# Optimization experiments

Measured on AMD Instinct MI355X. Metric: run time of the kernel, lower is better.

Reference implementation:

```python
"""Two-layer hybrid streaming encoder trunk, one inference step serving two request groups that share all weights.

Each layer:
  x += W_out( concat[ RG-LRU group (512), short gated conv group (256), chunked spatial-gating MLP group (256) ] )
       where all groups read slices of ONE combined input projection of RMSNorm(x)
  x += CrossAttn_4heads( RMSNorm(x), memory K/V )
  x += ConvFFN( RMSNorm(x) )   (gated MLP, causal depthwise conv width 3 on the gate branch)
Final RMSNorm.

Inputs:
  x_prompt (BATCH, SEQ, D_MODEL), x_sample (DEC_BATCH, DEC_SEQ, D_MODEL), mem_prompt (BATCH, 256, D_MODEL)
  cache_mem_k, cache_mem_v (DEPTH, DEC_BATCH, 256, 4, 256)
  state_conv_a (DEPTH, DEC_BATCH, 3, 512)     last 3 pre-conv rows of the RG-LRU branch
  state_h_a    (DEPTH, DEC_BATCH, 512)        RG-LRU hidden state
  state_conv_b (DEPTH, DEC_BATCH, 2, 256)     last 2 rows of C*(W_in x) of the short-conv mixer
  state_conv_ffn (DEPTH, DEC_BATCH, 2, D_FF)  last 2 up-projected gate rows of the ConvFFN
  followed by the weights.
Output tuple:
  (y_prompt (BATCH, SEQ, D_MODEL), y_sample (DEC_BATCH, DEC_SEQ, D_MODEL),
   new_conv_a_prompt (DEPTH, BATCH, 3, 512), new_h_a_prompt (DEPTH, BATCH, 512),
   new_conv_b_prompt (DEPTH, BATCH, 2, 256), new_conv_ffn_prompt (DEPTH, BATCH, 2, D_FF),
   new_mem_k_prompt, new_mem_v_prompt (DEPTH, BATCH, 256, 4, 256),
   new_conv_a_sample (DEPTH, DEC_BATCH, 3, 512), new_h_a_sample (DEPTH, DEC_BATCH, 512),
   new_conv_b_sample (DEPTH, DEC_BATCH, 2, 256), new_conv_ffn_sample (DEPTH, DEC_BATCH, 2, D_FF),
   new_v_chunk_sample (DEPTH, DEC_BATCH, DEC_SEQ, 256))
"""
import jax, jax.numpy as jnp
from jax import lax

D_MODEL = 1024
BATCH = 8
SEQ = 4096
DEPTH = 2
DEC_BATCH = 8
DEC_SEQ = 32

D_MIX = D_MODEL
A_WIDTH = D_MIX // 2
A_HEADS = 8
A_HD = A_WIDTH // A_HEADS
A_CONV = 4
RG_C = 8.0
B_WIDTH = D_MIX // 4
B_CONV = 3
C_WIDTH = D_MIX // 4
C_HEADS = 4
C_HD = C_WIDTH // C_HEADS
MLP_CHUNK = 128
N_MEM = 256
X_HEADS = 4
X_HD = D_MODEL // X_HEADS
D_FF = ((8 * D_MODEL // 3 + 127) // 128) * 128
FFN_CONV = 3
EPS = 1e-6
IN_COLS = 2 * A_WIDTH + 3 * B_WIDTH + 2 * C_WIDTH
SPLITS = (A_WIDTH, 2 * A_WIDTH, 2 * A_WIDTH + B_WIDTH, 2 * A_WIDTH + 2 * B_WIDTH,
          2 * A_WIDTH + 3 * B_WIDTH, 2 * A_WIDTH + 3 * B_WIDTH + C_WIDTH)


def rms_norm(x, g):
    x32 = x.astype(jnp.float32)
    y = x32 * lax.rsqrt(jnp.mean(x32 * x32, axis=-1, keepdims=True) + EPS)
    return (y * g.astype(jnp.float32)).astype(x.dtype)


def group_rms_norm(x, g):
    bsz, t, _ = x.shape
    xg = x.reshape(bsz, t, C_HEADS, C_HD).astype(jnp.float32)
    y = xg * lax.rsqrt(jnp.mean(xg * xg, axis=-1, keepdims=True) + EPS)
    return (y.reshape(bsz, t, C_WIDTH) * g.astype(jnp.float32)).astype(x.dtype)


def causal_dwconv(x, prev, w):
    width = w.shape[0]
    t = x.shape[1]
    xp = jnp.concatenate([prev.astype(x.dtype), x], axis=1)
    y = xp[:, 0:t] * w[0]
    for k in range(1, width):
        y = y + xp[:, k:k + t] * w[k]
    return y, xp[:, t:]


def rg_lru(x, h0, w_r, b_r, w_i, b_i, lam):
    bsz, t, _ = x.shape
    f32 = jnp.float32
    x32 = x.astype(f32)
    xh = x32.reshape(bsz, t, A_HEADS, A_HD)
    r = jax.nn.sigmoid(jnp.einsum('bthi,hij->bthj', xh, w_r.astype(f32)).reshape(bsz, t, A_WIDTH) + b_r.astype(f32))
    gi = jax.nn.sigmoid(jnp.einsum('bthi,hij->bthj', xh, w_i.astype(f32)).reshape(bsz, t, A_WIDTH) + b_i.astype(f32))
    log_a = -RG_C * r * jax.nn.softplus(-lam.astype(f32))
    a = jnp.exp(log_a)
    b = jnp.sqrt(-jnp.expm1(2.0 * log_a)) * (gi * x32)
    b = b.at[:, 0].add(a[:, 0] * h0.astype(f32))

    def combine(left, right):
        a_l, b_l = left
        a_r, b_rr = right
        return a_l * a_r, a_r * b_l + b_rr

    _, h = lax.associative_scan(combine, (a, b), axis=1)
    return h.astype(x.dtype), h[:, -1].astype(x.dtype)


def chunk_spatial_gate(u, v, w_s, b_s):
    bsz, t, _ = v.shape
    L = min(t, MLP_CHUNK)
    n = t // L
    mask = jnp.tril(jnp.ones((L, L), dtype=bool))
    w = jnp.where(mask, w_s[:, :L, :L], 0)
    vc = v.reshape(bsz, n, L, C_HEADS, C_HD)
    bias = jnp.transpose(b_s[:, :L])[None, None, :, :, None]
    mixed = jnp.einsum('hts,bnshc->bnthc', w, vc) + bias
    return u * mixed.reshape(bsz, t, C_WIDTH)


def memory_kv(mem, w_k, w_v):
    bsz, m, _ = mem.shape
    k = (mem @ w_k).reshape(bsz, m, X_HEADS, X_HD)
    v = (mem @ w_v).reshape(bsz, m, X_HEADS, X_HD)
    return k, v


def cross_attend(xn, k, v, w_q, w_o):
    bsz, t, _ = xn.shape
    f32 = jnp.float32
    q = (xn @ w_q).reshape(bsz, t, X_HEADS, X_HD)
    s = jnp.einsum('bthd,bmhd->bhtm', q.astype(f32), k.astype(f32)) * (X_HD ** -0.5)
    p = jax.nn.softmax(s, axis=-1)
    o = jnp.einsum('bhtm,bmhd->bthd', p, v.astype(f32)).astype(xn.dtype)
    return o.reshape(bsz, t, D_MODEL) @ w_o


def trunk_layer(x, mem_k, mem_v, conv_a_prev, h_prev, conv_b_prev, ffn_prev, lp):
    xn = rms_norm(x, lp['g_mix'])
    z = xn @ lp['w_in']
    xa, ga, xb, gb, gc, uc, vc = jnp.split(z, SPLITS, axis=-1)
    xa, conv_a_new = causal_dwconv(xa, conv_a_prev, lp['conv_a_w'])
    xa = xa + lp['conv_a_b']
    ha, h_new = rg_lru(xa, h_prev, lp['w_rg'], lp['b_rg'], lp['w_ig'], lp['b_ig'], lp['lam'])
    y_a = jax.nn.gelu(ga) * ha
    zb, conv_b_new = causal_dwconv(gc * xb, conv_b_prev, lp['conv_b_w'])
    y_b = gb * zb
    uc = jax.nn.gelu(uc)
    vc = group_rms_norm(jax.nn.gelu(vc), lp['g_v'])
    y_c = chunk_spatial_gate(uc, vc, lp['w_s'], lp['b_s'])
    x = x + jnp.concatenate([y_a, y_b, y_c], axis=-1) @ lp['w_out']
    x = x + cross_attend(rms_norm(x, lp['g_x']), mem_k, mem_v, lp['w_q'], lp['w_o'])
    gu = rms_norm(x, lp['g_ffn']) @ lp['w_up']
    g, u = jnp.split(gu, 2, axis=-1)
    g, ffn_new = causal_dwconv(g, ffn_prev, lp['conv_f_w'])
    x = x + (jax.nn.silu(g) * u) @ lp['w_down']
    return x, conv_a_new, h_new, conv_b_new, ffn_new, vc


def setup_inputs(seed: int = 0) -> dict:
    key = jax.random.key(seed)
    ks = iter(jax.random.split(key, 40))

    def nrm(shape, scale):
        return jax.random.normal(next(ks), shape, jnp.float32) * scale

    def gain(shape):
        return 1.0 + nrm(shape, 0.05)

    u = jax.random.uniform(next(ks), (DEPTH, A_WIDTH), jnp.float32, minval=0.9, maxval=0.999)
    a_base = u ** (1.0 / RG_C)
    lam = jnp.log(a_base) - jnp.log1p(-a_base)
    return {
        "x_prompt": nrm((BATCH, SEQ, D_MODEL), 1.0),
        "x_sample": nrm((DEC_BATCH, DEC_SEQ, D_MODEL), 1.0),
        "mem_prompt": nrm((BATCH, N_MEM, D_MODEL), 1.0),
        "cache_mem_k": nrm((DEPTH, DEC_BATCH, N_MEM, X_HEADS, X_HD), 1.0),
        "cache_mem_v": nrm((DEPTH, DEC_BATCH, N_MEM, X_HEADS, X_HD), 1.0),
        "state_conv_a": nrm((DEPTH, DEC_BATCH, A_CONV - 1, A_WIDTH), 1.0),
        "state_h_a": nrm((DEPTH, DEC_BATCH, A_WIDTH), 0.5),
        "state_conv_b": nrm((DEPTH, DEC_BATCH, B_CONV - 1, B_WIDTH), 1.0),
        "state_conv_ffn": nrm((DEPTH, DEC_BATCH, FFN_CONV - 1, D_FF), 1.0),
        "g_mix": gain((DEPTH, D_MODEL)),
        "w_in": nrm((DEPTH, D_MODEL, IN_COLS), D_MODEL ** -0.5),
        "conv_a_w": nrm((DEPTH, A_CONV, A_WIDTH), A_CONV ** -0.5),
        "conv_a_b": nrm((DEPTH, A_WIDTH), 0.02),
        "w_rg": nrm((DEPTH, A_HEADS, A_HD, A_HD), A_HD ** -0.5),
        "b_rg": nrm((DEPTH, A_WIDTH), 0.02),
        "w_ig": nrm((DEPTH, A_HEADS, A_HD, A_HD), A_HD ** -0.5),
        "b_ig": nrm((DEPTH, A_WIDTH), 0.02),
        "lam": lam,
        "conv_b_w": nrm((DEPTH, B_CONV, B_WIDTH), B_CONV ** -0.5),
        "g_v": gain((DEPTH, C_WIDTH)),
        "w_s": nrm((DEPTH, C_HEADS, MLP_CHUNK, MLP_CHUNK), 0.5 * MLP_CHUNK ** -0.5),
        "b_s": 1.0 + nrm((DEPTH, C_HEADS, MLP_CHUNK), 0.1),
        "w_out": nrm((DEPTH, D_MIX, D_MODEL), D_MIX ** -0.5),
        "g_x": gain((DEPTH, D_MODEL)),
        "w_q": nrm((DEPTH, D_MODEL, D_MODEL), D_MODEL ** -0.5),
        "w_k": nrm((DEPTH, D_MODEL, D_MODEL), D_MODEL ** -0.5),
        "w_v": nrm((DEPTH, D_MODEL, D_MODEL), D_MODEL ** -0.5),
        "w_o": nrm((DEPTH, D_MODEL, D_MODEL), D_MODEL ** -0.5),
        "g_ffn": gain((DEPTH, D_MODEL)),
        "w_up": nrm((DEPTH, D_MODEL, 2 * D_FF), D_MODEL ** -0.5),
        "conv_f_w": nrm((DEPTH, FFN_CONV, D_FF), FFN_CONV ** -0.5),
        "w_down": nrm((DEPTH, D_FF, D_MODEL), D_FF ** -0.5),
        "g_final": gain((D_MODEL,)),
    }


def reference(x_prompt, x_sample, mem_prompt, cache_mem_k, cache_mem_v, state_conv_a, state_h_a,
              state_conv_b, state_conv_ffn, g_mix, w_in, conv_a_w, conv_a_b, w_rg, b_rg, w_ig, b_ig,
              lam, conv_b_w, g_v, w_s, b_s, w_out, g_x, w_q, w_k, w_v, w_o, g_ffn, w_up, conv_f_w,
              w_down, g_final):
    bp = x_prompt.shape[0]
    xp, xs = x_prompt, x_sample
    p_ca, p_h, p_cb, p_cf, p_mk, p_mv = [], [], [], [], [], []
    s_ca, s_h, s_cb, s_cf, s_vc = [], [], [], [], []
    for l in range(DEPTH):
        lp = dict(g_mix=g_mix[l], w_in=w_in[l], conv_a_w=conv_a_w[l], conv_a_b=conv_a_b[l],
                  w_rg=w_rg[l], b_rg=b_rg[l], w_ig=w_ig[l], b_ig=b_ig[l], lam=lam[l],
                  conv_b_w=conv_b_w[l], g_v=g_v[l], w_s=w_s[l], b_s=b_s[l], w_out=w_out[l],
                  g_x=g_x[l], w_q=w_q[l], w_o=w_o[l], g_ffn=g_ffn[l], w_up=w_up[l],
                  conv_f_w=conv_f_w[l], w_down=w_down[l])
        mk, mv = memory_kv(mem_prompt, w_k[l], w_v[l])
        dt = xp.dtype
        xp, ca, hh, cb, cf, _ = trunk_layer(
            xp, mk, mv,
            jnp.zeros((bp, A_CONV - 1, A_WIDTH), dt), jnp.zeros((bp, A_WIDTH), dt),
            jnp.zeros((bp, B_CONV - 1, B_WIDTH), dt), jnp.zeros((bp, FFN_CONV - 1, D_FF), dt), lp)
        p_ca.append(ca); p_h.append(hh); p_cb.append(cb); p_cf.append(cf); p_mk.append(mk); p_mv.append(mv)
        xs, ca2, hh2, cb2, cf2, vc2 = trunk_layer(
            xs, cache_mem_k[l], cache_mem_v[l], state_conv_a[l], state_h_a[l],
            state_conv_b[l], state_conv_ffn[l], lp)
        s_ca.append(ca2); s_h.append(hh2); s_cb.append(cb2); s_cf.append(cf2); s_vc.append(vc2)
    y_prompt = rms_norm(xp, g_final)
    y_sample = rms_norm(xs, g_final)
    return (y_prompt, y_sample,
            jnp.stack(p_ca), jnp.stack(p_h), jnp.stack(p_cb), jnp.stack(p_cf), jnp.stack(p_mk), jnp.stack(p_mv),
            jnp.stack(s_ca), jnp.stack(s_h), jnp.stack(s_cb), jnp.stack(s_cf), jnp.stack(s_vc))
```

## Files before the change

### kernel.hip

```cpp
#include <hip/hip_runtime.h>
#include <hip/hip_cooperative_groups.h>
#include <cstdio>
#include <cstdint>
namespace cg = cooperative_groups;
#ifndef PROBE
#define PROBE 0
#endif

#define LAS __attribute__((address_space(3)))
typedef unsigned short bf16_t;
typedef short bf16x8 __attribute__((ext_vector_type(8)));
typedef float f32x4 __attribute__((ext_vector_type(4)));
typedef float f32x2 __attribute__((ext_vector_type(2)));
typedef unsigned u32x4 __attribute__((ext_vector_type(4)));
typedef unsigned u32x2 __attribute__((ext_vector_type(2)));

constexpr int D = 1024, BP = 8, SEQ = 4096, BS = 8, TS = 32, DEPTH = 2;
constexpr int MP = BP * SEQ, MS = BS * TS, MT = MP + MS;
constexpr int INC = 2304, DFF = 2816, NMEM = 256, AW = 512, BW = 256, CW = 256;
constexpr int Z_XA = 0, Z_GA = 512, Z_XB = 1024, Z_GB = 1280, Z_GC = 1536, Z_UC = 1792, Z_VC = 2048;
constexpr float EPS = 1e-6f;
constexpr int NWAVES = 8, NTHREADS = 512;

constexpr size_t O_YP = 0, O_YS = O_YP + (size_t)MP * D, O_CAP = O_YS + (size_t)MS * D, O_HAP = O_CAP + DEPTH * BP * 3 * AW,
                 O_CBP = O_HAP + DEPTH * BP * AW, O_CFP = O_CBP + DEPTH * BP * 2 * BW, O_MKP = O_CFP + DEPTH * BP * 2 * DFF,
                 O_MVP = O_MKP + (size_t)DEPTH * BP * NMEM * D, O_CAS = O_MVP + (size_t)DEPTH * BP * NMEM * D, O_HAS = O_CAS + DEPTH * BS * 3 * AW,
                 O_CBS = O_HAS + DEPTH * BS * AW, O_CFS = O_CBS + DEPTH * BS * 2 * BW, O_VCS = O_CFS + DEPTH * BS * 2 * DFF,
                 O_END = O_VCS + DEPTH * BS * TS * CW;

constexpr size_t MiB = 1u << 20;
constexpr size_t WS_WIN = 0, WS_WOUT = 5 * MiB, WS_WQ = 7 * MiB, WS_WK = 9 * MiB, WS_WV = 11 * MiB, WS_WO = 13 * MiB, WS_WUP = 15 * MiB, WS_WDN = 26 * MiB;
constexpr size_t WS_MEMB = 32 * MiB, WS_KBP = 36 * MiB, WS_VTP = 40 * MiB, WS_KBS = 44 * MiB, WS_VTS = 48 * MiB, WS_WST = 52 * MiB, WS_GT = WS_WST + 131072, WS_AGG = 53 * MiB, WS_SS = 54 * MiB + 256 * 1024, WS_BAR = 55 * MiB + 512 * 1024;
constexpr size_t WS_XN = 56 * MiB, WS_BIG = 121 * MiB;
constexpr size_t B_Z = WS_BIG, B_HLOC = WS_BIG + 146 * MiB, B_PCUM = WS_BIG + 211 * MiB, B_Y = WS_BIG + 276 * MiB;
constexpr size_t B_Q = WS_BIG, B_P = WS_BIG + 65 * MiB, B_O = WS_BIG + 130 * MiB, B_PS = WS_BIG + 195 * MiB;
constexpr size_t B_GU = WS_BIG;
constexpr size_t B_GUS = WS_BIG + 200 * MiB;
constexpr size_t B_SBG = WS_BIG + 204 * MiB, B_SBU = WS_BIG + 207 * MiB, B_SBL = WS_BIG + 210 * MiB;
constexpr size_t WS_END = WS_BIG + (size_t)MT * 2 * DFF * 2;
constexpr size_t WS_SSP = 476 * MiB;
static_assert(WS_END <= WS_SSP && WS_SSP + (size_t)7 * MT * 64 <= 512 * MiB, "workspace");
static_assert(WS_XN + (size_t)MT * D * 2 <= WS_BIG, "xn");
constexpr size_t WS_SSS = WS_SSP + (((size_t)7 * MT * 16 + 4095) / 4096) * 4096;
static_assert(WS_SSS + 7 * 256 * 32 * 4 <= 480 * MiB, "sss");
constexpr size_t WSEL1 = 480 * MiB, KSEL1 = 418 * MiB;
static_assert(WS_WDN + (size_t)D * DFF * 2 + WSEL1 <= 512 * MiB && WS_KBS + KSEL1 >= WS_BIG + 341 * MiB && WS_GT + 131072 + KSEL1 <= WS_SSP, "second buffer set");

constexpr int LDS_RING = 131072, LDS_EX = LDS_RING, LDS_MISC = LDS_EX + 8192, LDS_BYTES = 147456;

enum { I_XP = 0, I_XS, I_MEM, I_CK, I_CV, I_SCA, I_SHA, I_SCB, I_SCF, I_GMIX, I_WIN, I_CAW, I_CAB, I_WRG, I_BRG, I_WIG, I_BIG, I_LAM, I_CBW, I_GV, I_WS, I_BSS,
       I_WOUT, I_GX, I_WQ, I_WK, I_WV, I_WO, I_GFFN, I_WUP, I_CFW, I_WDN, I_GFIN, N_IN };

struct Args { const float* in[N_IN]; float* out; unsigned char* ws; };

__device__ __forceinline__ unsigned f2bf(float f) { unsigned u = __builtin_bit_cast(unsigned, f); return (u + 0x7fffu + ((u >> 16) & 1u)) >> 16; }
__device__ __forceinline__ unsigned pk2(float lo, float hi) { return f2bf(lo) | (f2bf(hi) << 16); }
__device__ __forceinline__ float bf2f(unsigned v) { return __builtin_bit_cast(float, v << 16); }
__device__ __forceinline__ float bflo(unsigned w) { return __builtin_bit_cast(float, w << 16); }
__device__ __forceinline__ float bfhi(unsigned w) { return __builtin_bit_cast(float, w & 0xffff0000u); }
__device__ __forceinline__ unsigned cvt_pk_bf16(float lo, float hi) { unsigned r; asm volatile("v_cvt_pk_bf16_f32 %0, %1, %2" : "=v"(r) : "v"(lo), "v"(hi)); return r; }
__device__ __forceinline__ float fexp(float x) { return __builtin_amdgcn_exp2f(x * 1.4426950408889634f); }
__device__ __forceinline__ float sigm(float x) { return __builtin_amdgcn_rcpf(1.0f + fexp(-x)); }
__device__ __forceinline__ float gelu_t(float x) { const float u = 0.7978845608028654f * (x + 0.044715f * x * x * x); return x * sigm(2.0f * u); }
__device__ __forceinline__ float silu(float x) { return x * sigm(x); }
__device__ __forceinline__ float shx(float v, int m, int lane) { return __builtin_bit_cast(float, __builtin_amdgcn_ds_bpermute((lane ^ m) << 2, __builtin_bit_cast(int, v))); }
__device__ __forceinline__ float wave_sum(float v, int lane) {
#pragma unroll
    for (int o = 1; o < 64; o <<= 1) v += shx(v, o, lane);
    return v;
}
#define LDS_WAIT() asm volatile("s_waitcnt lgkmcnt(0)" ::: "memory")
__device__ __forceinline__ float ss_rstd(f32x4 p) { return 1.0f / sqrtf(((p[0] + p[1]) + (p[2] + p[3])) * (1.f / 1024.f) + 1e-6f); }
__device__ __forceinline__ int opaque_tid(int wave_s) { int l; asm volatile("v_mbcnt_lo_u32_b32 %0, -1, 0\n\tv_mbcnt_hi_u32_b32 %0, -1, %0" : "=v"(l)); return wave_s * 64 + l; }

namespace pg8 {
constexpr int BM = 256, BK = 64, HALF = 128, HTB = HALF * BK * 2, NXCD = 8, WGM = 8;
__device__ __forceinline__ int lds_byte(int r, int c) { const int st = (r >> 4) * 2 + (c >> 5), rr = r & 15, cc = c & 31, ob = rr * 64 + cc * 2; return st * 1024 + (ob ^ (((ob >> 9) & 1) << 5)); }
__device__ __forceinline__ void stage_rc(int b, int& R, int& C) { const int st = b / 1024, sb = b % 1024, swz = sb ^ (((sb >> 9) & 1) << 5); R = (st >> 1) * 16 + swz / 64; C = (st & 1) * 32 + (swz % 64) / 2; }
__device__ __forceinline__ int perm32(int rho) { const int n = rho >> 4, i = rho & 15; return 8 * (i >> 2) + 4 * n + (i & 3); }

struct Unit { int pm, pn; };
struct Gemm { const bf16_t* A; const bf16_t* Bt; int lda, ldb, K; };

struct GSched {
    int nM, nN, nwg, G, c, mode;
    size_t aPm, aPn, bPn, bPm; int bShift;
    __device__ __forceinline__ void init(int nM_, int nN_, int G_, int c_) { nM = nM_; nN = nN_; nwg = nM * nN; G = G_; c = c_; mode = 0; aPm = 0; aPn = 0; bPn = 0; bPm = 0; bShift = 0; }
    __device__ __forceinline__ bool next(int i, Unit& u) const {
        const long L = (long)i * G + c; if (L >= nwg) return false;
        int wgid = (int)L; { const int q = nwg / NXCD, r = nwg % NXCD, xcd = wgid % NXCD, off = wgid / NXCD; wgid = (xcd < r ? xcd * (q + 1) : r * (q + 1) + (xcd - r) * q) + off; }
        const int nig = WGM * nN, gid = wgid / nig, fm = gid * WGM, gsz = (nM - fm) < WGM ? (nM - fm) : WGM;
        u.pm = fm + ((wgid % nig) % gsz); u.pn = (wgid % nig) / gsz; return true;
    }
    __device__ __forceinline__ size_t offA(const Unit& u) const { return mode == 1 ? (size_t)(u.pn & 3) * 512 : (mode == 2 ? (size_t)(u.pn & 3) * 4096 + (size_t)(u.pn >> 2) * 512 : (size_t)u.pm * aPm + (size_t)u.pn * aPn); }
    __device__ __forceinline__ size_t offB(const Unit& u) const { return mode == 1 ? (size_t)(u.pn >> 2) * (256 * 1024 * 2) + (size_t)(u.pn & 3) * 512 : (mode == 2 ? (size_t)(u.pn & 3) * (256 * 2048 * 2) + (size_t)(u.pn >> 2) * 512 : (size_t)u.pn * bPn + (size_t)(u.pm >> bShift) * bPm); }
};

struct EpiBf16 {
    static constexpr bool PERM = true;
    bf16_t* O; int ldc; float scale; const float* ss; int smp;
    __device__ __forceinline__ void operator()(f32x4 (&acc)[2][2][4][2], const Unit& u, int wr, int wc, int fr, int fq, LAS unsigned char*) const {
        asm volatile("" : "+v"(fr), "+v"(fq)); asm volatile("" : "+s"(wr), "+s"(wc));
        const int row0 = u.pm * BM + wr * 64 + fr, col0 = (smp ? (u.pn & 3) : u.pn) * BM + wc * 32 + 8 * fq;
        f32x4 rs[2][4];
#pragma unroll
        for (int ai = 0; ai < 2; ++ai)
#pragma unroll
            for (int m = 0; m < 4; ++m) rs[ai][m] = ss ? *(const f32x4*)(ss + (size_t)(row0 + ai * HALF + m * 16) * 4) : (f32x4){0.f, 0.f, 0.f, 0.f};
#pragma unroll
// ... 359 lines not shown
    __syncthreads();
}


struct SG2 { const bf16_t* A; const bf16_t* Bt; int lda, ldb, K, N; bf16_t* O; int ldc; float scale; int mode; float* ssp; };
__device__ __forceinline__ float sq8(bf16x8 a) { float q = 0.f;
#pragma unroll
    for (int i = 0; i < 8; ++i) { const float f = bf2f((unsigned)(unsigned short)a[i]); q += f * f; } return q; }
__device__ __forceinline__ void sgemm2(LAS unsigned char* lds, const SG2 g, int ubase, int G, int wave, int tid) {
    const int lane = tid & 63, fr = lane & 15, fq = lane >> 4, rt = wave & 3, ch = wave >> 2;
    const int nunits = (g.N / 64) * 4, nsl = g.K / 64;
    int R, C; pg8::stage_rc(tid * 16, R, C);
    const unsigned offA = (unsigned)(R * g.lda + C) * 2u, offB = (unsigned)(R * g.ldb + C) * 2u;
    const int aoff = pg8::lds_byte(rt * 16 + fr, fq * 8), boff = pg8::lds_byte(ch * 32 + fr, fq * 8);
    for (int un = ubase; un >= 0 && un < nunits; un += G) {
        const int cgp = un >> 2, rg = un & 3;
        const char* gA = (const char*)(g.A + (size_t)rg * 64 * g.lda) + offA; const char* gB = (const char*)(g.Bt + (size_t)cgp * 64 * g.ldb) + offB;
#define SG2_STAGE(sl) do { LAS unsigned char* d_ = lds + ((sl) & 3) * 16384 + wave * 1024; \
        __builtin_amdgcn_global_load_lds((const unsigned*)(gA + (size_t)(sl) * 128), (LAS unsigned*)d_, 16, 0, 0); \
        __builtin_amdgcn_global_load_lds((const unsigned*)(gB + (size_t)(sl) * 128), (LAS unsigned*)(d_ + 8192), 16, 0, 0); } while (0)
        asm volatile("s_waitcnt vmcnt(0)" ::: "memory");
        SG2_STAGE(0); SG2_STAGE(1);
        f32x4 acc[2] = {(f32x4){0.f, 0.f, 0.f, 0.f}, (f32x4){0.f, 0.f, 0.f, 0.f}}; float q = 0.f;
        for (int sl = 0; sl < nsl; ++sl) {
            if (sl + 1 < nsl) asm volatile("s_waitcnt vmcnt(2)" ::: "memory"); else asm volatile("s_waitcnt vmcnt(0)" ::: "memory");
            __builtin_amdgcn_s_barrier(); asm volatile("" ::: "memory");
            if (sl + 2 < nsl) SG2_STAGE(sl + 2);
            LAS unsigned char* b_ = lds + (sl & 3) * 16384;
#pragma unroll
            for (int ks = 0; ks < 2; ++ks) {
                const bf16x8 a = *(const LAS bf16x8*)(b_ + aoff + ks * 1024);
#pragma unroll
                for (int c = 0; c < 2; ++c) { const bf16x8 b = *(const LAS bf16x8*)(b_ + 8192 + boff + c * 2048 + ks * 1024);
                    acc[c] = __builtin_amdgcn_mfma_f32_16x16x32_bf16(b, a, acc[c], 0, 0, 0); }
                if (g.mode == 1) q += sq8(a);
            }
        }
#undef SG2_STAGE
        const int row = rg * 64 + rt * 16 + fr, col = cgp * 64 + ch * 32 + fq * 4;
        bf16_t* op = g.O + (size_t)row * g.ldc + col;
        if (g.mode == 1) {
            q += shx(q, 16, lane); q += shx(q, 32, lane);
            const float sc = g.scale / sqrtf(q * (1.f / 1024.f) + EPS);
#pragma unroll
            for (int c = 0; c < 2; ++c) { const f32x4 v = acc[c] * sc; u32x2 w; w.x = cvt_pk_bf16(v[0], v[1]); w.y = cvt_pk_bf16(v[2], v[3]); *(u32x2*)(op + c * 16) = w; }
        } else {
            const u32x2 p0 = *(const u32x2*)op, p1 = *(const u32x2*)(op + 16); float qq = 0.f;
            { const float v0 = bflo(p0.x) + acc[0][0], v1 = bfhi(p0.x) + acc[0][1], v2 = bflo(p0.y) + acc[0][2], v3 = bfhi(p0.y) + acc[0][3];
              u32x2 w; w.x = cvt_pk_bf16(v0, v1); w.y = cvt_pk_bf16(v2, v3); *(u32x2*)op = w; qq += (v0 * v0 + v1 * v1) + (v2 * v2 + v3 * v3); }
            { const float v0 = bflo(p1.x) + acc[1][0], v1 = bfhi(p1.x) + acc[1][1], v2 = bflo(p1.y) + acc[1][2], v3 = bfhi(p1.y) + acc[1][3];
              u32x2 w; w.x = cvt_pk_bf16(v0, v1); w.y = cvt_pk_bf16(v2, v3); *(u32x2*)(op + 16) = w; qq += (v0 * v0 + v1 * v1) + (v2 * v2 + v3 * v3); }
            qq += shx(qq, 16, lane); qq += shx(qq, 32, lane);
            if (fq == 0) g.ssp[row * 32 + cgp * 2 + ch] = qq;
        }
        asm volatile("s_waitcnt vmcnt(0) lgkmcnt(0)" ::: "memory"); __builtin_amdgcn_s_barrier(); asm volatile("" ::: "memory");
    }
}
__device__ __forceinline__ void sample_ss_reduce(const float* sss, float* ssq, int tid) {
    if (tid < 256) { const f32x4* p = (const f32x4*)(sss + tid * 32); float t = 0.f;
#pragma unroll
        for (int i = 0; i < 8; ++i) { const f32x4 v = p[i]; t += (v[0] + v[1]) + (v[2] + v[3]); }
        *(f32x4*)(ssq + (size_t)(MP + tid) * 4) = (f32x4){t, 0.f, 0.f, 0.f}; }
    asm volatile("s_waitcnt vmcnt(0)" ::: "memory"); __syncthreads();
}

__device__ __forceinline__ void transpose_item(const float* W, int K, int N, bf16_t* WT, LAS float* scr, int item, int lane, const float* gain = nullptr, int gu = 0) {
    const int nblk = N / 32, kb = item / nblk, nb = item % nblk, k0 = 64 * kb, n0 = 32 * nb;
    {
        f32x4 v[8];
#pragma unroll
        for (int i = 0; i < 8; ++i) v[i] = *(const f32x4*)(W + (size_t)(k0 + (lane >> 3) + 8 * i) * N + n0 + (lane & 7) * 4);
#pragma unroll
        for (int i = 0; i < 8; ++i) { const int kk = (lane >> 3) + 8 * i; f32x4 w = v[i]; if (gain) w = w * gain[k0 + kk];
            LAS float* d = scr + kk * 33 + (lane & 7) * 4; d[0] = w[0]; d[1] = w[1]; d[2] = w[2]; d[3] = w[3]; }
    }
    LDS_WAIT();
    const int c = lane & 7;
#pragma unroll
    for (int j = 0; j < 4; ++j) { const int n = (lane >> 3) + 8 * j; const LAS float* s = scr + (8 * c) * 33 + n;
        u32x4 o; o.x = pk2(s[0 * 33], s[1 * 33]); o.y = pk2(s[2 * 33], s[3 * 33]); o.z = pk2(s[4 * 33], s[5 * 33]); o.w = pk2(s[6 * 33], s[7 * 33]);
        int drow = n0 + n; if (gu) { const int up = drow >= gu, f = up ? drow - gu : drow; drow = ((f >> 7) << 8) + (up << 7) + (f & 127); }
        *(u32x4*)(WT + (size_t)drow * K + k0 + 8 * c) = o; }
    LDS_WAIT();
}

__device__ __forceinline__ void first_rows(const float* Xp, const float* Xs, bf16_t* XNo, float* ss, int gw, int NGW, int lane) {
    for (int m0 = gw; m0 < MT; m0 += 2 * NGW) {
        const int m1 = m0 + NGW; const bool two = m1 < MT; const int mb = two ? m1 : m0;
        const f32x4* xa = (const f32x4*)(m0 < MP ? Xp + (size_t)m0 * D : Xs + (size_t)(m0 - MP) * D) + lane;
        const f32x4* xb = (const f32x4*)(mb < MP ? Xp + (size_t)mb * D : Xs + (size_t)(mb - MP) * D) + lane;
        f32x4 va[4], vb[4]; float sa = 0.f, sb = 0.f;
#pragma unroll
        for (int j = 0; j < 4; ++j) { va[j] = xa[64 * j]; vb[j] = xb[64 * j]; }
#pragma unroll
        for (int j = 0; j < 4; ++j) { sa += (va[j].x * va[j].x + va[j].y * va[j].y) + (va[j].z * va[j].z + va[j].w * va[j].w); sb += (vb[j].x * vb[j].x + vb[j].y * vb[j].y) + (vb[j].z * vb[j].z + vb[j].w * vb[j].w); }
        sa = wave_sum(sa, lane); sb = wave_sum(sb, lane);
        if (lane < 4) { ss[(size_t)m0 * 4 + lane] = lane == 0 ? sa : 0.f; if (two) ss[(size_t)m1 * 4 + lane] = lane == 0 ? sb : 0.f; }
        u32x2* oa = (u32x2*)(XNo + (size_t)m0 * D) + lane; u32x2* ob = (u32x2*)(XNo + (size_t)mb * D) + lane;
#pragma unroll
        for (int j = 0; j < 4; ++j) { u32x2 w; w.x = pk2(va[j].x, va[j].y); w.y = pk2(va[j].z, va[j].w); oa[64 * j] = w; if (two) { w.x = pk2(vb[j].x, vb[j].y); w.y = pk2(vb[j].z, vb[j].w); ob[64 * j] = w; } }
    }
}

typedef __attribute__((address_space(4))) const unsigned char* kptr_t;
typedef const float* cfp_t; typedef float* fp_t; typedef unsigned char* ucp_t;
#define INP(k) (*(const __attribute__((address_space(4))) cfp_t*)(kp + 8 * (k)))
// ... 83 lines not shown
    }
#define GRID_SYNC() do { kptr_t kp_ = (kptr_t)__builtin_amdgcn_kernarg_segment_ptr(); asm volatile("" : "+s"(kp_)); \
        XcdBarrier b_; b_.bar = (unsigned*)(*(const __attribute__((address_space(4))) ucp_t*)(kp_ + 8 * N_IN + 8) + WS_BAR); b_.x = xb_xcc_id(); b_.st = (volatile LAS unsigned*)(lds + LDS_MISC); \
        xcd_barrier(b_); if (PROBE == 3) xcd_barrier(b_); } while (0)

    for (int l = 0; l < DEPTH; ++l) {
        const size_t wsel = (size_t)(l & 1) * WSEL1, ksel = (size_t)(l & 1) * KSEL1;
        if (l == 0)
        for (int dup0 = 0; dup0 < ((PROBE == 1 || PROBE == 5) ? 2 : 1); ++dup0) {
        {
            LANE_STATE();
            convert_layer(kp, ws, lds, l, 0, 1, gw, NGW, gt, NGT, lane, wave);
            if (l == 0) first_rows(INP(I_XP), INP(I_XS), XN, SSQ(0), gw, NGW, lane);
        }
        GRID_SYNC();
        }
        {
            LANE_STATE();
            KVSched S; S.G = G; S.c = bid >= 160 ? bid - 160 : -1; S.ws = (const char*)ws; S.wsel = wsel;
            pg8::Gemm g{(const bf16_t*)nullptr, (const bf16_t*)nullptr, D, D, D};
            pg8::EpiKV E{out + O_MKP + (size_t)l * BP * NMEM * D, out + O_MVP + (size_t)l * BP * NMEM * D, KBP, VTP};
            pg8::gemm_phase<pg8::EpiKV, KVSched, true>(lds, g, S, E, wave_s);
        }
#define GEMM_BF16(s_) do { const int s = (s_); pg8::GSched S; pg8::Gemm g; pg8::EpiBf16 E; E.scale = 1.f; E.ss = nullptr; E.smp = 0; \
        if (s == 0) { S.init(MT / 256, INC / 256, G, bid); S.aPm = (size_t)256 * D * 2; S.bPn = (size_t)256 * D * 2; g = pg8::Gemm{XN, WIN_T, D, D, D}; E.O = gZ; E.ldc = INC; E.ss = SSQ(3 * l); } \
        else if (s == 1) { S.init(MP / 256, D / 256, G, bid); S.aPm = (size_t)256 * D * 2; S.bPn = (size_t)256 * D * 2; g = pg8::Gemm{XN, WQ_T, D, D, D}; E.O = gQ; E.ldc = D; E.scale = 0.0625f; E.ss = SSQ(3 * l + 1); } \
        else if (s == 2) { S.init(MP / 256, 4, G, bid); S.aPm = (size_t)256 * D * 2; S.aPn = 512; S.bPn = (size_t)256 * 2048 * 2; S.bPm = 512; S.bShift = 4; g = pg8::Gemm{gP, VTP, D, 2048, 256}; E.O = gO; E.ldc = D; } \
        else { S.init(1, 32, G, (bid + G - 64) % G); S.mode = 2; g = pg8::Gemm{PS, VTS, 8192, 2048, 256}; E.O = gO + (size_t)MP * D; E.ldc = D; E.smp = 1; } \
        pg8::gemm_phase<pg8::EpiBf16, pg8::GSched, true>(lds, g, S, E, wave_s); } while (0)
#define GEMM_RES(s_) do { const int s = (s_); pg8::GSched S; S.init(MP / 256, D / 256, G, bid); pg8::Gemm g; \
        if (s == 0) { g = pg8::Gemm{gY, WOUT_T, D, D, D}; S.aPm = (size_t)256 * D * 2; } \
        else if (s == 1) { g = pg8::Gemm{gO, WO_T, D, D, D}; S.aPm = (size_t)256 * D * 2; } \
        else { g = pg8::Gemm{GU, WDN_T, DFF, DFF, DFF}; S.aPm = (size_t)256 * DFF * 2; } \
        S.bPn = (size_t)256 * g.ldb * 2; \
        pg8::EpiResid E{XN, SSQ(3 * l + 1 + s)}; \
        pg8::gemm_phase<pg8::EpiResid, pg8::GSched, true>(lds, g, S, E, wave_s); } while (0)

        for (int rep = 0; rep < 13; ++rep) { if (rep == 4 || rep == 9 || rep == 11) continue;
          const int ndup = ((PROBE == 1 && (rep == 1 || rep == 2)) || (PROBE == 4 && rep == 1) || (PROBE == 6 && rep == 2)) ? 2 : ((PROBE == 2 && (rep == 0 || rep == 5 || rep == 6 || rep == 7 || rep == 10)) ? 2 : 1);
          for (int dup = 0; dup < ndup; ++dup) {
            if (rep == 0 || rep == 5 || rep == 7) {
                LANE_STATE();
                const int s0 = rep == 0 ? 0 : (rep == 5 ? 1 : 2), ns = rep == 7 ? 2 : 1;
                if (rep == 0 && l > 0) {
                    pg8::GSched S0; S0.init(MT / 256, INC / 256, G, bid); pg8::Unit u0; bool own = false;
                    for (int i = 0; S0.next(i, u0); ++i) own = own || (u0.pm == 128);
                    if (own) sample_ss_reduce(SSS(3 * l), SSQ(3 * l), tid);
                }
                for (int q = 0; q < ns; ++q) GEMM_BF16(s0 + q);
                if (rep == 5) { LANE_STATE(); const SG2 sg{XN + (size_t)MP * D, WQ_T, D, D, D, D, gQ + (size_t)MP * D, D, 0.0625f, 1, nullptr}; sgemm2(lds, sg, bid, G, wave, tid); }
                if (rep == 5 && l + 1 < DEPTH) { LANE_STATE(); if (bid >= 4) convert_layer(kp, ws, lds, l + 1, 1, 3, gw - 4 * NWAVES, NGW - 4 * NWAVES, gt - 4 * NTHREADS, NGT - 4 * NTHREADS, lane, wave); }
            } else if (rep == 10) {
                LANE_STATE();
                pg8::GSched S; S.init(MT / 256, 2 * DFF / 256, G, bid); S.aPm = (size_t)256 * D * 2; S.bPn = (size_t)256 * D * 2;
                { pg8::Unit u0; bool own = false; for (int i = 0; S.next(i, u0); ++i) own = own || (u0.pm == 128); if (own) sample_ss_reduce(SSS(3 * l + 2), SSQ(3 * l + 2), tid); }
                const pg8::Gemm g{XN, WUP_T, D, D, D};
                const pg8::EpiAct E{GU, INP(I_SCF) + (size_t)l * BS * 2 * DFF, out + O_CFS + (size_t)l * BS * 2 * DFF, SBG, SBU, SBL, INP(I_CFW) + (size_t)l * 3 * DFF, SSQ(3 * l + 2)};
                pg8::gemm_phase<pg8::EpiAct, pg8::GSched, true>(lds, g, S, E, wave_s);
            } else if (rep == 1) {
                LANE_STATE();
                {
                    LAS bf16_t* vT = (LAS bf16_t*)lds;
                    constexpr int VP = 136;
                    const float* gvp = INP(I_GV) + l * CW; const float* bsp = INP(I_BSS) + l * 4 * 128;
                    for (int un = (bid + G / 2) % G; un < 8 + 256; un += G) {
                        int rowbase, nrows, sb = -1;
                        if (un < 8) { sb = un; rowbase = MP + un * TS; nrows = TS; } else { rowbase = (un - 8) * 128; nrows = 128; }
                        {
                            const int rl = tid >> 5, cgp = tid & 31;
                            f32x4 g0 = *(const f32x4*)(gvp + cgp * 8), g1 = *(const f32x4*)(gvp + cgp * 8 + 4);
                            for (int p = 0; p < nrows / 16; ++p) {
                                const int r = p * 16 + rl;
                                const u32x4 raw = *(const u32x4*)(gZ + (size_t)(rowbase + r) * INC + Z_VC + cgp * 8);
                                float v[8] = {bflo(raw.x), bfhi(raw.x), bflo(raw.y), bfhi(raw.y), bflo(raw.z), bfhi(raw.z), bflo(raw.w), bfhi(raw.w)};
                                float ss = 0.f;
#pragma unroll
                                for (int k = 0; k < 8; ++k) { v[k] = gelu_t(v[k]); ss += v[k] * v[k]; }
                                ss += shx(ss, 1, lane); ss += shx(ss, 2, lane); ss += shx(ss, 4, lane);
                                const float rstd = 1.0f / sqrtf(ss * (1.f / 64.f) + EPS);
                                const float gg[8] = {g0.x, g0.y, g0.z, g0.w, g1.x, g1.y, g1.z, g1.w};
#pragma unroll
                                for (int k = 0; k < 8; ++k) { v[k] = v[k] * rstd * gg[k]; vT[(cgp * 8 + k) * VP + r] = (bf16_t)f2bf(v[k]); }
                                if (sb >= 0) { float* vo = out + O_VCS + ((size_t)(l * BS + sb) * TS + r) * CW + cgp * 8;
                                    *(f32x4*)vo = (f32x4){v[0], v[1], v[2], v[3]}; *(f32x4*)(vo + 4) = (f32x4){v[4], v[5], v[6], v[7]}; }
                            }
                        }
                        __syncthreads();
                        {
                            const int hh = wave & 3, rh = wave >> 2, fr = lane & 15, fq = lane >> 4;
                            const int nmt = nrows == 128 ? 4 : (rh == 0 ? 2 : 0);
                            for (int mi = 0; mi < nmt; ++mi) {
                                const int mt = rh * 4 + mi, nks = (mt * 16 + 15) / 32 + 1;
                                f32x4 acc[4];
#pragma unroll
                                for (int n = 0; n < 4; ++n) acc[n] = (f32x4){0.f, 0.f, 0.f, 0.f};
                                for (int ks = 0; ks < nks; ++ks) {
                                    const bf16x8 a = *(const bf16x8*)(WST + ((size_t)(hh * 128 + mt * 16 + fr) * 128 + ks * 32 + fq * 8));
#pragma unroll
                                    for (int n = 0; n < 4; ++n) { const bf16x8 b = *(const LAS bf16x8*)(vT + (hh * 64 + n * 16 + fr) * VP + ks * 32 + fq * 8);
                                        acc[n] = __builtin_amdgcn_mfma_f32_16x16x32_bf16(b, a, acc[n], 0, 0, 0); }
                                }
                                { const int t = mt * 16 + fr; const float bias = bsp[hh * 128 + t]; const size_t row = (size_t)(rowbase + t);
#pragma unroll
                                    for (int n = 0; n < 4; ++n) { const int c = hh * 64 + n * 16 + fq * 4; const u32x2 uq = *(const u32x2*)(gZ + row * INC + Z_UC + c);
                                        u32x2 w; w.x = pk2(gelu_t(bflo(uq.x)) * (acc[n][0] + bias), gelu_t(bfhi(uq.x)) * (acc[n][1] + bias)); w.y = pk2(gelu_t(bflo(uq.y)) * (acc[n][2] + bias), gelu_t(bfhi(uq.y)) * (acc[n][3] + bias));
                                        *(u32x2*)(gY + row * D + 768 + c) = w; } }
                            }
                        }
                        __syncthreads();
                    }
                }
// ... 2 lines not shown
                    LAS bf16_t* tile = (LAS bf16_t*)wl;
                    LAS float* pre_r = (LAS float*)(wl + 2560);
                    LAS float* pre_i = (LAS float*)(wl + 2560 + 4096);
                    LAS float* xcf = (LAS float*)(wl + 2560 + 8192);
                    const int fr = lane & 15, fq = lane >> 4;
                    for (int un = gw; un < 64 + 2048; un += NGW) {
                        int b, hd, rowbase, nrows, t0; bool smp = un < 64;
                        if (smp) { b = un >> 3; hd = un & 7; rowbase = MP + b * TS; nrows = TS; t0 = 0; }
                        else { const int v = un - 64; const int ch = v & 31; hd = (v >> 5) & 7; b = v >> 8; t0 = ch * 128; rowbase = b * SEQ + t0; nrows = 128; }
                        const int cidx = l * AW + hd * 64 + lane;
                        const float br = INP(I_BRG)[cidx], bi = INP(I_BIG)[cidx];
                        const float c8sp = 8.0f * log1pf(__expf(-INP(I_LAM)[cidx]));
                        const float* caw = INP(I_CAW) + (size_t)l * 4 * AW + hd * 64 + lane;
                        const float cw0 = caw[0], cw1 = caw[AW], cw2 = caw[2 * AW], cw3 = caw[3 * AW], cb = INP(I_CAB)[cidx];
                        bf16x8 bR[4][2], bI[4][2];
#pragma unroll
                        for (int n = 0; n < 4; ++n)
#pragma unroll
                            for (int ks = 0; ks < 2; ++ks) { const size_t o_ = (size_t)(hd * 64 + n * 16 + fr) * 64 + ks * 32 + fq * 8;
                                bR[n][ks] = *(const bf16x8*)(GT_R + o_); bI[n][ks] = *(const bf16x8*)(GT_I + o_); }
                        float xm3 = 0.f, xm2 = 0.f, xm1 = 0.f;
                        if (smp) { const float* st = INP(I_SCA) + ((size_t)(l * BS + b) * 3) * AW + hd * 64 + lane; xm3 = st[0]; xm2 = st[AW]; xm1 = st[2 * AW]; }
                        else if (t0 > 0) { const bf16_t* zp = gZ + (size_t)(rowbase - 3) * INC + Z_XA + hd * 64 + lane; xm3 = bf2f(zp[0]); xm2 = bf2f(zp[INC]); xm1 = bf2f(zp[2 * INC]); }
                        float h = 0.f, pc = 1.f;
                        const bf16_t* zq = gZ + (size_t)(rowbase + (lane >> 3)) * INC + Z_XA + hd * 64 + (lane & 7) * 8;
                        float* hp = HLOC + (size_t)rowbase * AW + hd * 64 + lane; float* pp = PCUM + (size_t)rowbase * AW + hd * 64 + lane;
                        LAS bf16_t* xraw = (LAS bf16_t*)pre_r;
                        u32x4 xn0 = *(const u32x4*)zq, xn1 = *(const u32x4*)(zq + (size_t)8 * INC);
                        for (int st = 0; st < nrows / 16; ++st) {
                            *(LAS u32x4*)(xraw + (lane >> 3) * 64 + (lane & 7) * 8) = xn0; *(LAS u32x4*)(xraw + ((lane >> 3) + 8) * 64 + (lane & 7) * 8) = xn1;
                            zq += (size_t)16 * INC;
                            if (st + 1 < nrows / 16) { xn0 = *(const u32x4*)zq; xn1 = *(const u32x4*)(zq + (size_t)8 * INC); }
                            LDS_WAIT();
#pragma unroll
                            for (int i = 0; i < 16; ++i) { const float xv = bf2f(xraw[i * 64 + lane]);
                                const float xc = cw0 * xm3 + cw1 * xm2 + cw2 * xm1 + cw3 * xv + cb; xm3 = xm2; xm2 = xm1; xm1 = xv; xcf[i * 64 + lane] = xc; tile[i * 72 + lane] = (bf16_t)f2bf(xc); }
                            LDS_WAIT();
                            const bf16x8 a0 = *(const LAS bf16x8*)(tile + fr * 72 + fq * 8), a1 = *(const LAS bf16x8*)(tile + fr * 72 + 32 + fq * 8);
#pragma unroll
                            for (int n = 0; n < 4; ++n) {
                                f32x4 ar = (f32x4){0.f, 0.f, 0.f, 0.f}, ai = (f32x4){0.f, 0.f, 0.f, 0.f};
                                ar = __builtin_amdgcn_mfma_f32_16x16x32_bf16(a0, bR[n][0], ar, 0, 0, 0); ar = __builtin_amdgcn_mfma_f32_16x16x32_bf16(a1, bR[n][1], ar, 0, 0, 0);
                                ai = __builtin_amdgcn_mfma_f32_16x16x32_bf16(a0, bI[n][0], ai, 0, 0, 0); ai = __builtin_amdgcn_mfma_f32_16x16x32_bf16(a1, bI[n][1], ai, 0, 0, 0);
#pragma unroll
                                for (int j = 0; j < 4; ++j) { pre_r[(fq * 4 + j) * 64 + n * 16 + fr] = ar[j]; pre_i[(fq * 4 + j) * 64 + n * 16 + fr] = ai[j]; }
                            }
                            LDS_WAIT();
#pragma unroll 4
                            for (int i = 0; i < 16; ++i) {
                                const float r = sigm(pre_r[i * 64 + lane] + br), gi = sigm(pre_i[i * 64 + lane] + bi);
                                const float la = -c8sp * r; float a, om;
                                if (la > -0.125f) { const float x = 2.0f * la; om = -x * (1.0f + x * (0.5f + x * (0.16666667f + x * (0.041666668f + x * (0.0083333338f + x * 0.0013888889f))))); a = 1.0f + la * (1.0f + la * (0.5f + la * (0.16666667f + la * (0.041666668f + la * 0.0083333338f)))); }
                                else { a = __expf(la); om = -expm1f(2.0f * la); }
                                const float bm = sqrtf(om);
                                h = a * h + bm * gi * xcf[i * 64 + lane]; pc = pc * a;
                                *hp = h; *pp = pc; hp += AW; pp += AW;
                            }
                            LDS_WAIT();
                        }
                        AGG[(size_t)un * 128 + lane] = pc; AGG[(size_t)un * 128 + 64 + lane] = h;
                    }
                }
                {
                    const float* cbw = INP(I_CBW) + (size_t)l * 3 * BW;
                    for (int it = gt; it < (MT / 8) * 32; it += NGT) {
                        const int rb = it >> 5, c0 = (it & 31) * 8;
                        int b, t0, T, rowbase; const bool smp = rb >= MP / 8;
                        if (!smp) { b = rb >> 9; t0 = (rb & 511) * 8; T = SEQ; rowbase = rb * 8; } else { const int sbk = rb - MP / 8; b = sbk >> 2; t0 = (sbk & 3) * 8; T = TS; rowbase = MP + sbk * 8; }
                        u32x4 xq[10], cq[10], bq[8];
                        const bf16_t* zr = gZ + (size_t)rowbase * INC + c0;
#pragma unroll
                        for (int i = 0; i < 10; ++i) { if (i >= 2 || t0 > 0) { xq[i] = *(const u32x4*)(zr + (ptrdiff_t)(i - 2) * INC + Z_XB); cq[i] = *(const u32x4*)(zr + (ptrdiff_t)(i - 2) * INC + Z_GC); } else { xq[i] = (u32x4){0u, 0u, 0u, 0u}; cq[i] = (u32x4){0u, 0u, 0u, 0u}; } }
#pragma unroll
                        for (int i = 0; i < 8; ++i) bq[i] = *(const u32x4*)(zr + (size_t)i * INC + Z_GB);
                        float w0[8], w1[8], w2[8], pm2[8], pm1[8];
#pragma unroll
                        for (int k = 0; k < 8; ++k) { w0[k] = cbw[c0 + k]; w1[k] = cbw[BW + c0 + k]; w2[k] = cbw[2 * BW + c0 + k]; }
                        {
                            const float a_[8] = {bflo(xq[0].x) * bflo(cq[0].x), bfhi(xq[0].x) * bfhi(cq[0].x), bflo(xq[0].y) * bflo(cq[0].y), bfhi(xq[0].y) * bfhi(cq[0].y), bflo(xq[0].z) * bflo(cq[0].z), bfhi(xq[0].z) * bfhi(cq[0].z), bflo(xq[0].w) * bflo(cq[0].w), bfhi(xq[0].w) * bfhi(cq[0].w)};
                            const float b_[8] = {bflo(xq[1].x) * bflo(cq[1].x), bfhi(xq[1].x) * bfhi(cq[1].x), bflo(xq[1].y) * bflo(cq[1].y), bfhi(xq[1].y) * bfhi(cq[1].y), bflo(xq[1].z) * bflo(cq[1].z), bfhi(xq[1].z) * bfhi(cq[1].z), bflo(xq[1].w) * bflo(cq[1].w), bfhi(xq[1].w) * bfhi(cq[1].w)};
#pragma unroll
                            for (int k = 0; k < 8; ++k) { pm2[k] = a_[k]; pm1[k] = b_[k]; }
                        }
                        if (t0 == 0 && smp) { const float* st = INP(I_SCB) + ((size_t)(l * BS + b) * 2) * BW + c0;
#pragma unroll
                            for (int k = 0; k < 8; ++k) { pm2[k] = st[k]; pm1[k] = st[BW + k]; } }
#pragma unroll
                        for (int i = 0; i < 8; ++i) {
                            const u32x4 xb = xq[i + 2], gc = cq[i + 2], gb = bq[i];
                            const float pv[8] = {bflo(xb.x) * bflo(gc.x), bfhi(xb.x) * bfhi(gc.x), bflo(xb.y) * bflo(gc.y), bfhi(xb.y) * bfhi(gc.y), bflo(xb.z) * bflo(gc.z), bfhi(xb.z) * bfhi(gc.z), bflo(xb.w) * bflo(gc.w), bfhi(xb.w) * bfhi(gc.w)};
                            const float gbv[8] = {bflo(gb.x), bfhi(gb.x), bflo(gb.y), bfhi(gb.y), bflo(gb.z), bfhi(gb.z), bflo(gb.w), bfhi(gb.w)};
                            float yv[8];
#pragma unroll
                            for (int k = 0; k < 8; ++k) { yv[k] = gbv[k] * (w0[k] * pm2[k] + w1[k] * pm1[k] + w2[k] * pv[k]); pm2[k] = pm1[k]; pm1[k] = pv[k]; }
                            u32x4 w; w.x = pk2(yv[0], yv[1]); w.y = pk2(yv[2], yv[3]); w.z = pk2(yv[4], yv[5]); w.w = pk2(yv[6], yv[7]);
                            *(u32x4*)(gY + (size_t)(rowbase + i) * D + 512 + c0) = w;
                        }
                        if (t0 + 8 == T) { float* o = out + (smp ? O_CBS : O_CBP) + ((size_t)(l * 8 + b) * 2) * BW + c0;
#pragma unroll
                            for (int k = 0; k < 8; ++k) { o[k] = pm2[k]; o[BW + k] = pm1[k]; } }
                    }
                }
            } else if (rep == 2) {
                LANE_STATE();
                {
                    LAS float* cr = (LAS float*)lds;
                    for (int un = bid; un < 8 + 256; un += G) {
// ... 123 lines not shown
```

Measured before the change: 2.647 ms.

## Split sample-batch up-projection into dedicated fused GEMM with inline RMSNorm and conv-gate

The up-projection phase now schedules only the prompt rows through the generic tiled GEMM. The 256 sample rows go to a new small-tile routine, sgemm_act, which computes the RMS statistic from its own A loads, applies the causal depthwise conv and SiLU gate from state, and writes the new FFN conv state. This drops the separate sample sum-of-squares reduction and avoids padding a 256-row block through the big-tile scheduler. It also switches the bf16 pack helper to the hardware cvt_pk instruction and uses a raw sqrt intrinsic in the RG-LRU scan, both at small precision-semantics risk.

```diff
diff --git a/kernel.hip b/kernel.hip
--- a/kernel.hip
+++ b/kernel.hip
@@ -53,8 +53,8 @@
 
 struct Args { const float* in[N_IN]; float* out; unsigned char* ws; };
 
-__device__ __forceinline__ unsigned f2bf(float f) { unsigned u = __builtin_bit_cast(unsigned, f); return (u + 0x7fffu + ((u >> 16) & 1u)) >> 16; }
-__device__ __forceinline__ unsigned pk2(float lo, float hi) { return f2bf(lo) | (f2bf(hi) << 16); }
+__device__ __forceinline__ unsigned pk2(float lo, float hi) { unsigned r; asm("v_cvt_pk_bf16_f32 %0, %1, %2" : "=v"(r) : "v"(lo), "v"(hi)); return r; }
+__device__ __forceinline__ unsigned f2bf(float f) { return pk2(f, f) & 0xffffu; }
 __device__ __forceinline__ float bf2f(unsigned v) { return __builtin_bit_cast(float, v << 16); }
 __device__ __forceinline__ float bflo(unsigned w) { return __builtin_bit_cast(float, w << 16); }
 __device__ __forceinline__ float bfhi(unsigned w) { return __builtin_bit_cast(float, w & 0xffff0000u); }
@@ -520,6 +520,69 @@
               u32x2 w; w.x = cvt_pk_bf16(v0, v1); w.y = cvt_pk_bf16(v2, v3); *(u32x2*)(op + 16) = w; qq += (v0 * v0 + v1 * v1) + (v2 * v2 + v3 * v3); }
             qq += shx(qq, 16, lane); qq += shx(qq, 32, lane);
             if (fq == 0) g.ssp[row * 32 + cgp * 2 + ch] = qq;
+        }
+        asm volatile("s_waitcnt vmcnt(0) lgkmcnt(0)" ::: "memory"); __builtin_amdgcn_s_barrier(); asm volatile("" ::: "memory");
+    }
+}
+
+__device__ __forceinline__ void sgemm_act(LAS unsigned char* lds, const bf16_t* A, const bf16_t* Bt, bf16_t* Hs, const float* cfw, const float* scf, float* ocf, int ubase, int G, int wave, int tid) {
+    const int lane = tid & 63, fr = lane & 15, fq = lane >> 4, rt = wave & 3, ch = wave >> 2;
+    constexpr int nunits = (DFF / 64) * 4, nsl = D / 64, SLOT = 24576;
+    int R, C; pg8::stage_rc(tid * 16, R, C);
+    const unsigned off = (unsigned)(R * D + C) * 2u;
+    const int aoff = pg8::lds_byte(rt * 16 + fr, fq * 8), boff = pg8::lds_byte(fr, fq * 8) + 8192 + ch * 8192;
+    for (int un = ubase; un >= 0 && un < nunits; un += G) {
+        const int fg = un >> 2, rg = un & 3, brow = ((fg >> 1) << 8) + ((fg & 1) << 6);
+        const char* gA = (const char*)(A + (size_t)rg * 64 * D) + off; const char* gG = (const char*)(Bt + (size_t)brow * D) + off; const char* gU = (const char*)(Bt + (size_t)(brow + 128) * D) + off;
+#define SGA_STAGE(sl) do { LAS unsigned char* d_ = lds + ((sl) & 3) * SLOT + wave * 1024; \
+        __builtin_amdgcn_global_load_lds((const unsigned*)(gA + (size_t)(sl) * 128), (LAS unsigned*)d_, 16, 0, 0); \
+        __builtin_amdgcn_global_load_lds((const unsigned*)(gG + (size_t)(sl) * 128), (LAS unsigned*)(d_ + 8192), 16, 0, 0); \
+        __builtin_amdgcn_global_load_lds((const unsigned*)(gU + (size_t)(sl) * 128), (LAS unsigned*)(d_ + 16384), 16, 0, 0); } while (0)
+        asm volatile("s_waitcnt vmcnt(0)" ::: "memory");
+        SGA_STAGE(0); SGA_STAGE(1);
+        f32x4 acc[4]; float q = 0.f;
+#pragma unroll
+        for (int c = 0; c < 4; ++c) acc[c] = (f32x4){0.f, 0.f, 0.f, 0.f};
+        for (int sl = 0; sl < nsl; ++sl) {
+            if (sl + 1 < nsl) asm volatile("s_waitcnt vmcnt(3)" ::: "memory"); else asm volatile("s_waitcnt vmcnt(0)" ::: "memory");
+            __builtin_amdgcn_s_barrier(); asm volatile("" ::: "memory");
+            if (sl + 2 < nsl) SGA_STAGE(sl + 2);
+            LAS unsigned char* b_ = lds + (sl & 3) * SLOT;
+#pragma unroll
+            for (int ks = 0; ks < 2; ++ks) {
+                const bf16x8 a = *(const LAS bf16x8*)(b_ + aoff + ks * 1024);
+#pragma unroll
+                for (int c = 0; c < 4; ++c) { const bf16x8 b = *(const LAS bf16x8*)(b_ + boff + c * 2048 + ks * 1024);
+                    acc[c] = __builtin_amdgcn_mfma_f32_16x16x32_bf16(b, a, acc[c], 0, 0, 0); }
+                q += sq8(a);
+            }
+        }
+#undef SGA_STAGE
+        q += shx(q, 16, lane); q += shx(q, 32, lane);
+        const float rstd = 1.0f / sqrtf(q * (1.f / 1024.f) + EPS);
+        asm volatile("s_waitcnt lgkmcnt(0)" ::: "memory"); __builtin_amdgcn_s_barrier(); asm volatile("" ::: "memory");
+        LAS float* T = (LAS float*)(lds + ch * 20480);
+#pragma unroll
+        for (int c = 0; c < 4; ++c)
+#pragma unroll
+            for (int j = 0; j < 4; ++j) T[(rt * 16 + fr) * 65 + c * 16 + fq * 4 + j] = acc[c][j] * rstd;
+        asm volatile("s_waitcnt lgkmcnt(0)" ::: "memory"); __builtin_amdgcn_s_barrier(); asm volatile("" ::: "memory");
+        {
+            const LAS float* Gt = (const LAS float*)lds; const LAS float* Ut = (const LAS float*)(lds + 20480);
+            const int r = tid >> 3, f8 = (tid & 7) * 8, b = rg * 2 + (r >> 5), rr = r & 31, f = fg * 64 + f8;
+            const float* st = scf + (size_t)(b * 2) * DFF + f;
+            float hv[8], gv[8];
+#pragma unroll
+            for (int k = 0; k < 8; ++k) {
+                const float g0 = Gt[r * 65 + f8 + k];
+                const float gm1 = rr >= 1 ? Gt[(r - 1) * 65 + f8 + k] : st[DFF + k];
+                const float gm2 = rr >= 2 ? Gt[(r - 2) * 65 + f8 + k] : (rr == 1 ? st[DFF + k] : st[k]);
+                const float cv = cfw[f + k] * gm2 + cfw[DFF + f + k] * gm1 + cfw[2 * DFF + f + k] * g0;
+                hv[k] = silu(cv) * Ut[r * 65 + f8 + k]; gv[k] = g0;
+            }
+            u32x4 w; w.x = pk2(hv[0], hv[1]); w.y = pk2(hv[2], hv[3]); w.z = pk2(hv[4], hv[5]); w.w = pk2(hv[6], hv[7]);
+            *(u32x4*)(Hs + (size_t)(rg * 64 + r) * DFF + f) = w;
+            if (rr >= 30) { float* o = ocf + ((size_t)b * 2 + (rr - 30)) * DFF + f; *(f32x4*)o = (f32x4){gv[0], gv[1], gv[2], gv[3]}; *(f32x4*)(o + 4) = (f32x4){gv[4], gv[5], gv[6], gv[7]}; }
         }
         asm volatile("s_waitcnt vmcnt(0) lgkmcnt(0)" ::: "memory"); __builtin_amdgcn_s_barrier(); asm volatile("" ::: "memory");
     }
@@ -709,11 +772,11 @@
                 if (rep == 5 && l + 1 < DEPTH) { LANE_STATE(); if (bid >= 4) convert_layer(kp, ws, lds, l + 1, 1, 3, gw - 4 * NWAVES, NGW - 4 * NWAVES, gt - 4 * NTHREADS, NGT - 4 * NTHREADS, lane, wave); }
             } else if (rep == 10) {
                 LANE_STATE();
-                pg8::GSched S; S.init(MT / 256, 2 * DFF / 256, G, bid); S.aPm = (size_t)256 * D * 2; S.bPn = (size_t)256 * D * 2;
-                { pg8::Unit u0; bool own = false; for (int i = 0; S.next(i, u0); ++i) own = own || (u0.pm == 128); if (own) sample_ss_reduce(SSS(3 * l + 2), SSQ(3 * l + 2), tid); }
+                pg8::GSched S; S.init(MP / 256, 2 * DFF / 256, G, bid); S.aPm = (size_t)256 * D * 2; S.bPn = (size_t)256 * D * 2;
                 const pg8::Gemm g{XN, WUP_T, D, D, D};
                 const pg8::EpiAct E{GU, INP(I_SCF) + (size_t)l * BS * 2 * DFF, out + O_CFS + (size_t)l * BS * 2 * DFF, SBG, SBU, SBL, INP(I_CFW) + (size_t)l * 3 * DFF, SSQ(3 * l + 2)};
                 pg8::gemm_phase<pg8::EpiAct, pg8::GSched, true>(lds, g, S, E, wave_s);
+                { LANE_STATE(); sgemm_act(lds, XN + (size_t)MP * D, WUP_T, GU + (size_t)MP * DFF, INP(I_CFW) + (size_t)l * 3 * DFF, INP(I_SCF) + (size_t)l * BS * 2 * DFF, out + O_CFS + (size_t)l * BS * 2 * DFF, bid, G, wave, tid); }
             } else if (rep == 1) {
                 LANE_STATE();
                 {
@@ -822,7 +885,7 @@
                                 const float la = -c8sp * r; float a, om;
                                 if (la > -0.125f) { const float x = 2.0f * la; om = -x * (1.0f + x * (0.5f + x * (0.16666667f + x * (0.041666668f + x * (0.0083333338f + x * 0.0013888889f))))); a = 1.0f + la * (1.0f + la * (0.5f + la * (0.16666667f + la * (0.041666668f + la * 0.0083333338f)))); }
                                 else { a = __expf(la); om = -expm1f(2.0f * la); }
-                                const float bm = sqrtf(om);
+                                const float bm = __builtin_amdgcn_sqrtf(om);
                                 h = a * h + bm * gi * xcf[i * 64 + lane]; pc = pc * a;
                                 *hp = h; *pp = pc; hp += AW; pp += AW;
                             }
```

After: 2.619 ms. Within noise of the previous version (-1.1%).
